# Kernel optimization log

Measured on AMD Instinct MI355X. Metric: run time of the kernel, lower is better.

Reference implementation:

```python
import jax, jax.numpy as jnp
from jax import lax

D_MODEL = 1024
BATCH = 16
SEQ = 256
DEPTH = 2
DEC_BATCH = 2
DEC_SEQ = 4096
PAST_LEN = 512

GRID_W = 64
HEAD_DIM = 64
N_HEADS_A = 16
N_KV_A = 4
WINDOW = 128
BLOCK = 128
N_HEADS_B = 16
WIN_R = 8
WIN_C = 16
D_FF = 2816
CONV_W = 3
ROPE_BASE = 10000.0
EPS = 1e-6
SCALE = HEAD_DIM ** -0.5
N_A = (DEPTH + 1) // 2
N_B = DEPTH // 2


def rmsnorm(x, w):
    xf = x.astype(jnp.float32)
    y = xf * lax.rsqrt(jnp.mean(xf * xf, axis=-1, keepdims=True) + EPS)
    return (y * w.astype(jnp.float32)).astype(x.dtype)


def adaln(cond, w_ada, b_ada):
    m = jax.nn.silu(cond) @ w_ada + b_ada
    return [t[:, None, :] for t in jnp.split(m, 6, axis=-1)]


def modulate(h, shift, scale):
    return h * (1 + scale) + shift


def project_qkv(h, w_qkv, qn, kn, n_heads, n_kv):
    b, l, _ = h.shape
    qkv = h @ w_qkv
    q, k, v = jnp.split(qkv, [n_heads * HEAD_DIM, (n_heads + n_kv) * HEAD_DIM], axis=-1)
    q = rmsnorm(q.reshape(b, l, n_heads, HEAD_DIM), qn)
    k = rmsnorm(k.reshape(b, l, n_kv, HEAD_DIM), kn)
    v = v.reshape(b, l, n_kv, HEAD_DIM)
    return q, k, v


def rope_1d(x, pos):
    half = x.shape[-1] // 2
    freqs = ROPE_BASE ** (-jnp.arange(half, dtype=jnp.float32) / half)
    ang = pos.astype(jnp.float32)[:, None] * freqs[None, :]
    cos = jnp.cos(ang)[:, None, :]
    sin = jnp.sin(ang)[:, None, :]
    xf = x.astype(jnp.float32)
    x1, x2 = xf[..., :half], xf[..., half:]
    return jnp.concatenate([x1 * cos - x2 * sin, x2 * cos + x1 * sin], axis=-1).astype(x.dtype)


def rope_2d(x):
    t = jnp.arange(x.shape[1])
    half = HEAD_DIM // 2
    return jnp.concatenate([rope_1d(x[..., :half], t // GRID_W), rope_1d(x[..., half:], t % GRID_W)], axis=-1)


def context_attention(q, k, v, sink):
    b, lc, h, _ = q.shape
    n_kv = k.shape[2]
    g = h // n_kv
    qg = q.reshape(b, lc, n_kv, g, HEAD_DIM)
    s = jnp.einsum('bqkgd,bckd->bkgqc', qg, k).astype(jnp.float32) * SCALE
    if sink is not None:
        sk = jnp.broadcast_to(sink.astype(jnp.float32).reshape(n_kv, g)[None, :, :, None, None], s.shape[:-1] + (1,))
        s = jnp.concatenate([s, sk], axis=-1)
    p = jax.nn.softmax(s, axis=-1)[..., :lc].astype(v.dtype)
    o = jnp.einsum('bkgqc,bckd->bqkgd', p, v)
    return o.reshape(b, lc, h * HEAD_DIM)


def window_attention_latent(q, k, v, kc, vc, sink):
    b, l, h, _ = q.shape
    n_kv = k.shape[2]
    g = h // n_kv
    lc = kc.shape[1]
    nb = l // BLOCK
    qb = q.reshape(b, nb, BLOCK, n_kv, g, HEAD_DIM)
    pad = ((0, 0), (BLOCK, BLOCK), (0, 0), (0, 0))
    kp = jnp.pad(k, pad).reshape(b, nb + 2, BLOCK, n_kv, HEAD_DIM)
    vp = jnp.pad(v, pad).reshape(b, nb + 2, BLOCK, n_kv, HEAD_DIM)
    kb = jnp.concatenate([kp[:, :-2], kp[:, 1:-1], kp[:, 2:]], axis=2)
    vb = jnp.concatenate([vp[:, :-2], vp[:, 1:-1], vp[:, 2:]], axis=2)
    qpos = jnp.arange(nb)[:, None] * BLOCK + jnp.arange(BLOCK)[None, :]
    kpos = jnp.arange(nb)[:, None] * BLOCK - BLOCK + jnp.arange(3 * BLOCK)[None, :]
    valid = (jnp.abs(qpos[:, :, None] - kpos[:, None, :]) <= WINDOW) & (kpos[:, None, :] >= 0) & (kpos[:, None, :] < l)
    s_loc = jnp.einsum('bnqkgd,bnjkd->bkgnqj', qb, kb).astype(jnp.float32) * SCALE
    s_loc = jnp.where(valid[None, None, None], s_loc, -jnp.inf)
    s_ctx = jnp.einsum('bnqkgd,bckd->bkgnqc', qb, kc).astype(jnp.float32) * SCALE
    s_sink = jnp.broadcast_to(sink.astype(jnp.float32).reshape(n_kv, g)[None, :, :, None, None, None], s_loc.shape[:-1] + (1,))
    p = jax.nn.softmax(jnp.concatenate([s_loc, s_ctx, s_sink], axis=-1), axis=-1)
    p_loc = p[..., :3 * BLOCK].astype(v.dtype)
    p_ctx = p[..., 3 * BLOCK:3 * BLOCK + lc].astype(v.dtype)
    o = jnp.einsum('bkgnqj,bnjkd->bnqkgd', p_loc, vb) + jnp.einsum('bkgnqc,bckd->bnqkgd', p_ctx, vc)
    return o.reshape(b, l, h * HEAD_DIM)


def neighborhood_attention_latent(q, k, v, kc, vc, rpb):
    b, l, h, _ = q.shape
    rows = l // GRID_W
    wr = min(WIN_R, rows)
    r = jnp.arange(rows)
    rs = jnp.clip(r - wr // 2, 0, rows - wr)
    key_rows = rs[:, None] + jnp.arange(wr)[None, :]
    qg = q.reshape(b, rows, GRID_W, h, HEAD_DIM)
    kg = k.reshape(b, rows, GRID_W, h, HEAD_DIM)[:, key_rows]
    vg = v.reshape(b, rows, GRID_W, h, HEAD_DIM)[:, key_rows]
    col = jnp.arange(GRID_W)
    cs = jnp.clip(col - WIN_C // 2, 0, GRID_W - WIN_C)
    col_ok = (col[None, :] >= cs[:, None]) & (col[None, :] < cs[:, None] + WIN_C)
    dr = key_rows - r[:, None]
    dc = jnp.clip(col[None, :] - col[:, None], -(WIN_C - 1), WIN_C - 1)
    bias = rpb.astype(jnp.float32)[:, dr[:, None, :, None] + WIN_R - 1, dc[None, :, None, :] + WIN_C - 1]
    s_loc = jnp.einsum('brqhd,brikhd->bhrqik', qg, kg).astype(jnp.float32) * SCALE + bias[None]
    s_loc = jnp.where(col_ok[None, None, None, :, None, :], s_loc, -jnp.inf)
    s_loc = s_loc.reshape(b, h, rows, GRID_W, wr * GRID_W)
    s_ctx = jnp.einsum('brqhd,bchd->bhrqc', qg, kc).astype(jnp.float32) * SCALE
    p = jax.nn.softmax(jnp.concatenate([s_loc, s_ctx], axis=-1), axis=-1)
    p_loc = p[..., :wr * GRID_W].astype(v.dtype)
    p_ctx = p[..., wr * GRID_W:].astype(v.dtype)
    o = jnp.einsum('bhrqj,brjhd->brqhd', p_loc, vg.reshape(b, rows, wr * GRID_W, h, HEAD_DIM))
    o = o + jnp.einsum('bhrqc,bchd->brqhd', p_ctx, vc)
    return o.reshape(b, l, h * HEAD_DIM)


def conv_ffn(h, w_up, conv_w, conv_b, w_down):
    l = h.shape[1]
    u = h @ w_up
    half = CONV_W // 2
    up = jnp.pad(u, ((0, 0), (half, half), (0, 0)))
    u = sum(up[:, o:o + l] * conv_w[o] for o in range(CONV_W)) + conv_b
    gate, val = jnp.split(u, 2, axis=-1)
    return (jax.nn.silu(gate) * val) @ w_down


def setup_inputs(seed: int = 0) -> dict:
    key = jax.random.key(seed)
    ks = jax.random.split(key, 26)
    f32 = jnp.float32

    def nrm(k, shape, scale):
        return jax.random.normal(k, shape, f32) * scale

    qkv_a = (N_HEADS_A + 2 * N_KV_A) * HEAD_DIM
    qkv_b = 3 * N_HEADS_B * HEAD_DIM
    return {
        'x_prompt': nrm(ks[0], (BATCH, SEQ, D_MODEL), 1.0),
        'x_sample': nrm(ks[1], (DEC_BATCH, DEC_SEQ, D_MODEL), 1.0),
        'cache_k_a': nrm(ks[2], (DEC_BATCH, N_A, PAST_LEN, N_KV_A, HEAD_DIM), 1.0),
        'cache_v_a': nrm(ks[3], (DEC_BATCH, N_A, PAST_LEN, N_KV_A, HEAD_DIM), 1.0),
        'cache_k_b': nrm(ks[4], (DEC_BATCH, N_B, PAST_LEN, N_HEADS_B, HEAD_DIM), 1.0),
        'cache_v_b': nrm(ks[5], (DEC_BATCH, N_B, PAST_LEN, N_HEADS_B, HEAD_DIM), 1.0),
        'c': nrm(ks[6], (DEC_BATCH, D_MODEL), 1.0),
        'c_ctx': nrm(ks[7], (D_MODEL,), 1.0),
        'norm_attn_w': 1.0 + nrm(ks[8], (DEPTH, D_MODEL), 0.05),
        'norm_ffn_w': 1.0 + nrm(ks[9], (DEPTH, D_MODEL), 0.05),
        'w_ada': nrm(ks[10], (DEPTH, D_MODEL, 6 * D_MODEL), D_MODEL ** -0.5),
        'b_ada': nrm(ks[11], (DEPTH, 6 * D_MODEL), 0.02),
        'w_qkv_a': nrm(ks[12], (N_A, D_MODEL, qkv_a), D_MODEL ** -0.5),
        'q_norm_a': 1.0 + nrm(ks[13], (N_A, HEAD_DIM), 0.05),
        'k_norm_a': 1.0 + nrm(ks[14], (N_A, HEAD_DIM), 0.05),
        'sink_a': nrm(ks[15], (N_A, N_HEADS_A), 0.5),
        'w_o_a': nrm(ks[16], (N_A, N_HEADS_A * HEAD_DIM, D_MODEL), (N_HEADS_A * HEAD_DIM) ** -0.5),
        'w_qkv_b': nrm(ks[17], (N_B, D_MODEL, qkv_b), D_MODEL ** -0.5),
        'q_norm_b': 1.0 + nrm(ks[18], (N_B, HEAD_DIM), 0.05),
        'k_norm_b': 1.0 + nrm(ks[19], (N_B, HEAD_DIM), 0.05),
        'rpb_b': nrm(ks[20], (N_B, N_HEADS_B, 2 * WIN_R - 1, 2 * WIN_C - 1), 0.5),
        'w_o_b': nrm(ks[21], (N_B, N_HEADS_B * HEAD_DIM, D_MODEL), (N_HEADS_B * HEAD_DIM) ** -0.5),
        'w_up': nrm(ks[22], (DEPTH, D_MODEL, 2 * D_FF), D_MODEL ** -0.5),
        'conv_w': nrm(ks[23], (DEPTH, CONV_W, 2 * D_FF), 0.5),
        'conv_b': nrm(ks[24], (DEPTH, 2 * D_FF), 0.02),
        'w_down': nrm(ks[25], (DEPTH, D_FF, D_MODEL), D_FF ** -0.5),
    }


def reference(x_prompt, x_sample, cache_k_a, cache_v_a, cache_k_b, cache_v_b, c, c_ctx,
              norm_attn_w, norm_ffn_w, w_ada, b_ada,
              w_qkv_a, q_norm_a, k_norm_a, sink_a, w_o_a,
              w_qkv_b, q_norm_b, k_norm_b, rpb_b, w_o_b,
              w_up, conv_w, conv_b, w_down):
    xp = x_prompt
    xs = x_sample
    new_k_a, new_v_a, new_k_b, new_v_b = [], [], [], []
    for i in range(DEPTH):
        j = i // 2
        mp = adaln(c_ctx[None, :], w_ada[i], b_ada[i])
        ms = adaln(c, w_ada[i], b_ada[i])
        hp = modulate(rmsnorm(xp, norm_attn_w[i]), mp[0], mp[1])
        hs = modulate(rmsnorm(xs, norm_attn_w[i]), ms[0], ms[1])
        if i % 2 == 0:
            q, k, v = project_qkv(hp, w_qkv_a[j], q_norm_a[j], k_norm_a[j], N_HEADS_A, N_KV_A)
            op = context_attention(q, k, v, sink_a[j]) @ w_o_a[j]
            new_k_a.append(k)
            new_v_a.append(v)
            q, k, v = project_qkv(hs, w_qkv_a[j], q_norm_a[j], k_norm_a[j], N_HEADS_A, N_KV_A)
            o_s = window_attention_latent(rope_2d(q), rope_2d(k), v, cache_k_a[:, j], cache_v_a[:, j], sink_a[j]) @ w_o_a[j]
        else:
            q, k, v = project_qkv(hp, w_qkv_b[j], q_norm_b[j], k_norm_b[j], N_HEADS_B, N_HEADS_B)
            op = context_attention(q, k, v, None) @ w_o_b[j]
            new_k_b.append(k)
            new_v_b.append(v)
            q, k, v = project_qkv(hs, w_qkv_b[j], q_norm_b[j], k_norm_b[j], N_HEADS_B, N_HEADS_B)
            o_s = neighborhood_attention_latent(q, k, v, cache_k_b[:, j], cache_v_b[:, j], rpb_b[j]) @ w_o_b[j]
        xp = xp + mp[2] * op
        xs = xs + ms[2] * o_s
        hp = modulate(rmsnorm(xp, norm_ffn_w[i]), mp[3], mp[4])
        hs = modulate(rmsnorm(xs, norm_ffn_w[i]), ms[3], ms[4])
        xp = xp + mp[5] * conv_ffn(hp, w_up[i], conv_w[i], conv_b[i], w_down[i])
        xs = xs + ms[5] * conv_ffn(hs, w_up[i], conv_w[i], conv_b[i], w_down[i])
    return (xp, xs, jnp.stack(new_k_a, axis=1), jnp.stack(new_v_a, axis=1), jnp.stack(new_k_b, axis=1), jnp.stack(new_v_b, axis=1))
```

## Files before the change

kernel.hip:

```cpp
#include <hip/hip_runtime.h>
#include <hip/hip_cooperative_groups.h>
#include <cstdio>
#include <cstdint>
namespace cg = cooperative_groups;
namespace pg8 {
#define PG8_LAS __attribute__((address_space(3)))
typedef unsigned short bf16_t;
typedef short bf16x8 __attribute__((ext_vector_type(8)));
typedef float f32x4 __attribute__((ext_vector_type(4)));
typedef unsigned u32x4 __attribute__((ext_vector_type(4)));
constexpr int BM = 256, BK = 64, HALF = 128, HTB = HALF * BK * 2  , STAGE_BYTES = 8 * HTB, NXCD = 8, WGM = 8;

__host__ __device__ __forceinline__ int lds_byte(int r, int c) { const int st = (r >> 4) * 2 + (c >> 5), rr = r & 15, cc = c & 31, ob = rr * 64 + cc * 2; return st * 1024 + (ob ^ (((ob >> 9) & 1) << 5)); }
__host__ __device__ __forceinline__ void stage_rc(int b, int& R, int& C) { const int st = b / 1024, sb = b % 1024, swz = sb ^ (((sb >> 9) & 1) << 5); R = (st >> 1) * 16 + swz / 64; C = (st & 1) * 32 + (swz % 64) / 2; }
__host__ __device__ __forceinline__ int perm32(int rho) { const int n = rho >> 4, i = rho & 15; return 8 * (i >> 2) + 4 * n + (i & 3); }

struct Unit { int pm, pn; };
struct Gemm { const bf16_t* A; const bf16_t* Bt; int M, N, K; };

struct StaticOrder {
    int nM, nN, nwg, G, c;
    __host__ __device__ void init(int M, int N, int G_, int c_) { nM = M / BM; nN = N / BM; nwg = nM * nN; G = G_; c = c_; }
    __host__ __device__ bool next(int i, Unit& u) const {
        const long L = (long)i * G + c; if (L >= nwg) return false;
// ... 529 lines not shown
        float l = st.l[qb]; l += __shfl_xor(l, 16); l += __shfl_xor(l, 32);
        if (has_sink) l += fast_exp2(sink * LOG2E - st.m[qb]);
        const float inv = 1.0f / l;
        bf16_t* o = O + (size_t)(qrow0 + 16 * qb + fr) * DM + head * 64 + 4 * fq;
#pragma unroll
        for (int dt = 0; dt < 4; ++dt) { const f32x4 v = st.o[qb][dt] * inv; u32x2 w; w.x = cvt_pk_bf16(v[0], v[1]); w.y = cvt_pk_bf16(v[2], v[3]); *(u32x2*)(o + 16 * dt) = w; }
    }
}
__device__ __forceinline__ void attn_phase_a(const bf16_t* Q, const bf16_t* K, const bf16_t* VT, const bf16_t* Kc, const bf16_t* VTc, const float* sinkp, bf16_t* O, int gw, int ngw, int lane) {
    const int fr = lane & 15, fq = lane >> 4;
    for (int t = gw; t < 4096; t += ngw) {
        const int b = t >> 11, rem = t & 2047, kvh = rem >> 9, rem2 = rem & 511, qblk = ((rem2 >> 3) << 1) | (rem2 & 1), g = (rem2 & 7) >> 1;
        const int head = kvh * 4 + g, qpos0 = qblk * 32, seq0 = NCTXROWS + b * 4096, qrow0 = seq0 + qpos0;
        AttnState st; bf16x8 qf[2][2]; KVFrag cur, nxt;
        attn_init(st, qf, Q, qrow0, head, fr, fq);
        const int c0 = qblk - 4 < 0 ? 0 : qblk - 4, c1 = qblk + 4 > 127 ? 127 : qblk + 4;
        const bf16_t* kcp = Kc + (size_t)(b * 512) * 256 + kvh * 64; const bf16_t* vcp = VTc + (size_t)(b * 16 * 4 + kvh) * 2048;
        const bf16_t* klp = K + (size_t)seq0 * 256 + kvh * 64; const bf16_t* vlp = VT + (size_t)((seq0 >> 5) * 4 + kvh) * 2048;
        attn_load(cur, kcp, 256, vcp, fr, fq);
        for (int c = 0; c < 16; ++c) {
            if (c < 15) attn_load(nxt, kcp + (size_t)(32 * (c + 1)) * 256, 256, vcp + (size_t)(c + 1) * 4 * 2048, fr, fq);
            else attn_load(nxt, klp + (size_t)(32 * c0) * 256, 256, vlp + (size_t)c0 * 4 * 2048, fr, fq);
            attn_compute<0>(st, qf, cur, fr, fq, 0, 0, nullptr);
            cur = nxt;
        }
        for (int c = c0; c <= c1; ++c) {
            if (c < c1) attn_load(nxt, klp + (size_t)(32 * (c + 1)) * 256, 256, vlp + (size_t)(c + 1) * 4 * 2048, fr, fq);
            attn_compute<1>(st, qf, cur, fr, fq, 32 * c - qpos0, 0, nullptr);
            cur = nxt;
        }
        attn_finish(st, O, qrow0, head, fr, fq, true, sinkp[head]);
    }
    for (int t = gw; t < 2048; t += ngw) {
        const int b = t >> 7, rem = t & 127, kvh = rem >> 5, rem2 = rem & 31, qblk = ((rem2 >> 3) << 1) | (rem2 & 1), g = (rem2 & 7) >> 1;
        const int head = kvh * 4 + g, qrow0 = b * 256 + qblk * 32;
        AttnState st; bf16x8 qf[2][2]; KVFrag cur, nxt;
        attn_init(st, qf, Q, qrow0, head, fr, fq);
        const bf16_t* kp = K + (size_t)(b * 256) * 256 + kvh * 64; const bf16_t* vp = VT + (size_t)((b * 8) * 4 + kvh) * 2048;
        attn_load(cur, kp, 256, vp, fr, fq);
        for (int c = 0; c < 8; ++c) {
            if (c < 7) attn_load(nxt, kp + (size_t)(32 * (c + 1)) * 256, 256, vp + (size_t)(c + 1) * 4 * 2048, fr, fq);
            attn_compute<0>(st, qf, cur, fr, fq, 0, 0, nullptr);
            cur = nxt;
        }
        attn_finish(st, O, qrow0, head, fr, fq, true, sinkp[head]);
    }
}
__device__ __forceinline__ void attn_phase_b(const bf16_t* Q, const bf16_t* K, const bf16_t* VT, const bf16_t* Kc, const bf16_t* VTc, const float* rpb, bf16_t* O, int gw, int ngw, int lane, LAS float* btab) {
    const int fr = lane & 15, fq = lane >> 4;
    int cur_head = -1;
    for (int t = gw; t < 4096; t += ngw) {
        const int b = t >> 11, rem = t & 2047, head = rem >> 7, qblk = rem & 127, r = qblk >> 1, half = qblk & 1;
        const int seq0 = NCTXROWS + b * 4096, qrow0 = seq0 + qblk * 32;
        if (head != cur_head) { for (int i = lane; i < 465; i += 64) btab[i] = rpb[head * 465 + i] * LOG2E; cur_head = head; asm volatile("s_waitcnt lgkmcnt(0)" ::: "memory"); }
        AttnState st; bf16x8 qf[2][2]; KVFrag cur, nxt;
        attn_init(st, qf, Q, qrow0, head, fr, fq);
        int rs = r - 4; rs = rs < 0 ? 0 : (rs > 56 ? 56 : rs);
        const bf16_t* kcp = Kc + (size_t)(b * 512) * 1024 + head * 64; const bf16_t* vcp = VTc + (size_t)(b * 16 * 16 + head) * 2048;
        const bf16_t* klp = K + (size_t)(seq0 + rs * 64) * 1024 + head * 64; const bf16_t* vlp = VT + (size_t)(((seq0 + rs * 64) >> 5) * 16 + head) * 2048;
        attn_load(cur, kcp, 1024, vcp, fr, fq);
        for (int c = 0; c < 16; ++c) {
            if (c < 15) attn_load(nxt, kcp + (size_t)(32 * (c + 1)) * 1024, 1024, vcp + (size_t)(c + 1) * 16 * 2048, fr, fq);
            else attn_load(nxt, klp, 1024, vlp, fr, fq);
            attn_compute<0>(st, qf, cur, fr, fq, 0, 0, nullptr);
            cur = nxt;
        }
        for (int c = 0; c < 16; ++c) {
            if (c < 15) attn_load(nxt, klp + (size_t)(32 * (c + 1)) * 1024, 1024, vlp + (size_t)(c + 1) * 16 * 2048, fr, fq);
            attn_compute<2>(st, qf, cur, fr, fq, 32 * (c & 1), 32 * half, btab + (rs + (c >> 1) - r + 7) * 31);
            cur = nxt;
        }
        attn_finish(st, O, qrow0, head, fr, fq, false, 0.f);
    }
    for (int t = gw; t < 2048; t += ngw) {
        const int b = t >> 7, rem = t & 127, head = rem >> 3, qblk = rem & 7;
        const int qrow0 = b * 256 + qblk * 32;
        AttnState st; bf16x8 qf[2][2]; KVFrag cur, nxt;
        attn_init(st, qf, Q, qrow0, head, fr, fq);
        const bf16_t* kp = K + (size_t)(b * 256) * 1024 + head * 64; const bf16_t* vp = VT + (size_t)((b * 8) * 16 + head) * 2048;
        attn_load(cur, kp, 1024, vp, fr, fq);
        for (int c = 0; c < 8; ++c) {
            if (c < 7) attn_load(nxt, kp + (size_t)(32 * (c + 1)) * 1024, 1024, vp + (size_t)(c + 1) * 16 * 2048, fr, fq);
            attn_compute<0>(st, qf, cur, fr, fq, 0, 0, nullptr);
            cur = nxt;
        }
        attn_finish(st, O, qrow0, head, fr, fq, false, 0.f);
    }
}


constexpr int KV_LDS_OFF = 16384, KV_BUF_BYTES = 9728, KROW_B = 144, VROW_B = 80, V_OFF = 4608;
__device__ __forceinline__ u32x4 stage_load(const bf16_t* kp, int kld, const bf16_t* vp, int tid) {
    if (tid < 256) return *(const u32x4*)(kp + (size_t)(tid >> 3) * kld + (tid & 7) * 8);
    return *(const u32x4*)(vp + (tid - 256) * 8);
}
__device__ __forceinline__ void stage_store(LAS unsigned char* buf, u32x4 v, int tid) {
    if (tid < 256) *(LAS u32x4*)(buf + (tid >> 3) * KROW_B + (tid & 7) * 16) = v;
    else { const int e = tid - 256; *(LAS u32x4*)(buf + V_OFF + (e >> 2) * VROW_B + (e & 3) * 16) = v; }
}
__device__ __forceinline__ void frag_load(KVFrag& f, const LAS unsigned char* buf, int fr, int fq) {
#pragma unroll
    for (int t = 0; t < 2; ++t)
#pragma unroll
        for (int h2 = 0; h2 < 2; ++h2) f.kf[t][h2] = *(const LAS bf16x8*)(buf + (16 * t + fr) * KROW_B + 64 * h2 + 16 * fq);
#pragma unroll
    for (int dt = 0; dt < 4; ++dt) { const LAS unsigned char* v = buf + V_OFF + (16 * dt + fr) * VROW_B + 8 * fq; const u32x2 lo = *(const LAS u32x2*)v, hi = *(const LAS u32x2*)(v + 32);
        f.vf[dt] = __builtin_bit_cast(bf16x8, ((u32x4){lo.x, lo.y, hi.x, hi.y})); }
}

__device__ __forceinline__ void attn_compute_pair(AttnState& st, const bf16x8 (&qf)[2][2], const LAS unsigned char* ba, const LAS unsigned char* bb, int fr, int fq) {
    bf16x8 pfa[2], pfb[2]; float alpha[2];
    {
        bf16x8 ka[2][2], kb[2][2];
#pragma unroll
        for (int t = 0; t < 2; ++t)
#pragma unroll
            for (int h2 = 0; h2 < 2; ++h2) { ka[t][h2] = *(const LAS bf16x8*)(ba + (16 * t + fr) * KROW_B + 64 * h2 + 16 * fq); kb[t][h2] = *(const LAS bf16x8*)(bb + (16 * t + fr) * KROW_B + 64 * h2 + 16 * fq); }
#pragma unroll
        for (int qb = 0; qb < 2; ++qb) {
            const f32x4 z = (f32x4){0.f, 0.f, 0.f, 0.f};
            f32x4 s0 = MFMA16(ka[0][0], qf[qb][0], z); s0 = MFMA16(ka[0][1], qf[qb][1], s0);
            f32x4 s1 = MFMA16(ka[1][0], qf[qb][0], z); s1 = MFMA16(ka[1][1], qf[qb][1], s1);
            f32x4 s2 = MFMA16(kb[0][0], qf[qb][0], z); s2 = MFMA16(kb[0][1], qf[qb][1], s2);
            f32x4 s3 = MFMA16(kb[1][0], qf[qb][0], z); s3 = MFMA16(kb[1][1], qf[qb][1], s3);
            float sv[16];
#pragma unroll
            for (int j = 0; j < 4; ++j) { sv[j] = s0[j] * SCL2; sv[4 + j] = s1[j] * SCL2; sv[8 + j] = s2[j] * SCL2; sv[12 + j] = s3[j] * SCL2; }
            float cmax = sv[0];
#pragma unroll
            for (int j = 1; j < 16; ++j) cmax = fmaxf(cmax, sv[j]);
            cmax = fmaxf(cmax, __shfl_xor(cmax, 16)); cmax = fmaxf(cmax, __shfl_xor(cmax, 32));
            const float mnew = fmaxf(st.m[qb], cmax);
            alpha[qb] = fast_exp2(st.m[qb] - mnew);
            st.m[qb] = mnew;
            float p[16]; float ps = 0.f;
#pragma unroll
            for (int j = 0; j < 16; ++j) { p[j] = fast_exp2(sv[j] - mnew); ps += p[j]; }
            st.l[qb] = st.l[qb] * alpha[qb] + ps;
            u32x4 pa, pb;
            pa.x = cvt_pk_bf16(p[0], p[1]); pa.y = cvt_pk_bf16(p[2], p[3]); pa.z = cvt_pk_bf16(p[4], p[5]); pa.w = cvt_pk_bf16(p[6], p[7]);
            pb.x = cvt_pk_bf16(p[8], p[9]); pb.y = cvt_pk_bf16(p[10], p[11]); pb.z = cvt_pk_bf16(p[12], p[13]); pb.w = cvt_pk_bf16(p[14], p[15]);
            pfa[qb] = __builtin_bit_cast(bf16x8, pa); pfb[qb] = __builtin_bit_cast(bf16x8, pb);
        }
    }
#pragma unroll
    for (int dt = 0; dt < 4; ++dt) {
        const LAS unsigned char* va = ba + V_OFF + (16 * dt + fr) * VROW_B + 8 * fq; const LAS unsigned char* vb_ = bb + V_OFF + (16 * dt + fr) * VROW_B + 8 * fq;
        const u32x2 alo = *(const LAS u32x2*)va, ahi = *(const LAS u32x2*)(va + 32), blo = *(const LAS u32x2*)vb_, bhi = *(const LAS u32x2*)(vb_ + 32);
        const bf16x8 vfa = __builtin_bit_cast(bf16x8, ((u32x4){alo.x, alo.y, ahi.x, ahi.y})), vfb = __builtin_bit_cast(bf16x8, ((u32x4){blo.x, blo.y, bhi.x, bhi.y}));
#pragma unroll
        for (int qb = 0; qb < 2; ++qb) { st.o[qb][dt] = st.o[qb][dt] * alpha[qb]; st.o[qb][dt] = MFMA16(vfa, pfa[qb], st.o[qb][dt]); st.o[qb][dt] = MFMA16(vfb, pfb[qb], st.o[qb][dt]); }
    }
}
__device__ __forceinline__ void attn_pairs(AttnState& st, const bf16x8 (&qf)[2][2], const bf16_t* kp, int kld, const bf16_t* vp, int vstride, int NP, bool has_next, const bf16_t* kp2, const bf16_t* vp2,
                                           LAS unsigned char* kvb, int tid, int fr, int fq) {
    u32x4 sr0 = stage_load(kp, kld, vp, tid), sr1 = stage_load(kp + (size_t)32 * kld, kld, vp + vstride, tid);
    stage_store(kvb, sr0, tid); stage_store(kvb + KV_BUF_BYTES, sr1, tid);
    __syncthreads();
    for (int sp = 0; sp < NP; ++sp) {
        const bool more = sp + 1 < NP;
        if (more) { sr0 = stage_load(kp + (size_t)(32 * (2 * sp + 2)) * kld, kld, vp + (size_t)(2 * sp + 2) * vstride, tid); sr1 = stage_load(kp + (size_t)(32 * (2 * sp + 3)) * kld, kld, vp + (size_t)(2 * sp + 3) * vstride, tid); }
        else if (has_next) sr0 = stage_load(kp2, kld, vp2, tid);
        const LAS unsigned char* buf = kvb + (sp & 1) * 2 * KV_BUF_BYTES;
        attn_compute_pair(st, qf, buf, buf + KV_BUF_BYTES, fr, fq);
        LAS unsigned char* nb_ = kvb + ((sp + 1) & 1) * 2 * KV_BUF_BYTES;
        if (more) { stage_store(nb_, sr0, tid); stage_store(nb_ + KV_BUF_BYTES, sr1, tid); }
        else if (has_next) stage_store(nb_, sr0, tid);
        __syncthreads();
    }
}
__device__ __forceinline__ void attn_groups_a(const bf16_t* Q, const bf16_t* K, const bf16_t* VT, const bf16_t* Kc, const bf16_t* VTc, const float* sinkp, bf16_t* O, int vb, int nb, int tid, LAS unsigned char* lds) {
    const int lane = tid & 63, wave = __builtin_amdgcn_readfirstlane(tid >> 6), fr = lane & 15, fq = lane >> 4;
    LAS unsigned char* kvb = lds + KV_LDS_OFF;
    for (int g = vb; g < 512; g += nb) {
        const int t = g * 8 + wave;
        const int b = t >> 11, rem = t & 2047, kvh = rem >> 9, rem2 = rem & 511, qp = rem2 >> 3, qblk = (qp << 1) | (rem2 & 1), gh = (rem2 & 7) >> 1;
        const int head = kvh * 4 + gh, qpos0 = qblk * 32, seq0 = NCTXROWS + b * 4096, qrow0 = seq0 + qpos0;
        const int cmin = 2 * qp - 4 < 0 ? 0 : 2 * qp - 4, cmax = 2 * qp + 5 > 127 ? 127 : 2 * qp + 5, nsteps = 16 + (cmax - cmin + 1);
        AttnState st; bf16x8 qf[2][2]; KVFrag f;
        attn_init(st, qf, Q, qrow0, head, fr, fq);
        const bf16_t* kcp = Kc + (size_t)(b * 512) * 256 + kvh * 64; const bf16_t* vcp = VTc + (size_t)(b * 16 * 4 + kvh) * 2048;
        const bf16_t* klp = K + (size_t)seq0 * 256 + kvh * 64; const bf16_t* vlp = VT + (size_t)((seq0 >> 5) * 4 + kvh) * 2048;
        attn_pairs(st, qf, kcp, 256, vcp, 4 * 2048, 8, true, klp + (size_t)(32 * cmin) * 256, vlp + (size_t)cmin * 4 * 2048, kvb, tid, fr, fq);
        { const int nloc = nsteps - 16; u32x4 sr;
        for (int i = 0; i < nloc; ++i) { const int c = cmin + i;
            if (i + 1 < nloc) sr = stage_load(klp + (size_t)(32 * (c + 1)) * 256, 256, vlp + (size_t)(c + 1) * 4 * 2048, tid);
            if (c >= qblk - 4 && c <= qblk + 4) { frag_load(f, kvb + (i & 1) * 2 * KV_BUF_BYTES, fr, fq); attn_compute<1>(st, qf, f, fr, fq, 32 * c - qpos0, 0, nullptr); }
            if (i + 1 < nloc) stage_store(kvb + ((i + 1) & 1) * 2 * KV_BUF_BYTES, sr, tid);
            __syncthreads(); } }
        attn_finish(st, O, qrow0, head, fr, fq, true, sinkp[head]);
    }
    for (int g = vb; g < 256; g += nb) {
        const int t = g * 8 + wave;
        const int b = t >> 7, rem = t & 127, kvh = rem >> 5, rem2 = rem & 31, qblk = ((rem2 >> 3) << 1) | (rem2 & 1), gh = (rem2 & 7) >> 1;
        const int head = kvh * 4 + gh, qrow0 = b * 256 + qblk * 32;
        AttnState st; bf16x8 qf[2][2]; KVFrag f;
        attn_init(st, qf, Q, qrow0, head, fr, fq);
        const bf16_t* kp = K + (size_t)(b * 256) * 256 + kvh * 64; const bf16_t* vp = VT + (size_t)((b * 8) * 4 + kvh) * 2048;
        attn_pairs(st, qf, kp, 256, vp, 4 * 2048, 4, false, kp, vp, kvb, tid, fr, fq);
        attn_finish(st, O, qrow0, head, fr, fq, true, sinkp[head]);
    }
}
__device__ __forceinline__ void attn_groups_b(const bf16_t* Q, const bf16_t* K, const bf16_t* VT, const bf16_t* Kc, const bf16_t* VTc, const float* rpb, bf16_t* O, int vb, int nb, int tid, LAS unsigned char* lds) {
    const int lane = tid & 63, wave = __builtin_amdgcn_readfirstlane(tid >> 6), fr = lane & 15, fq = lane >> 4;
    LAS unsigned char* kvb = lds + KV_LDS_OFF;
    LAS float* btab = (LAS float*)(lds + wave * 2048);
    for (int g = vb; g < 512; g += nb) {
        const int b = g >> 8, head = (g >> 4) & 15, r0 = 4 * (g & 15), qblk = 2 * r0 + wave, r = r0 + (wave >> 1), half = wave & 1;
        const int seq0 = NCTXROWS + b * 4096, qrow0 = seq0 + qblk * 32;
        for (int i = lane; i < 465; i += 64) btab[i] = rpb[head * 465 + i] * LOG2E;
        int rmin = r0 - 4; rmin = rmin < 0 ? 0 : (rmin > 56 ? 56 : rmin);
        int rmax = r0 - 1; rmax = (rmax < 0 ? 0 : (rmax > 56 ? 56 : rmax)) + 7;
        int rs = r - 4; rs = rs < 0 ? 0 : (rs > 56 ? 56 : rs);
        const int nsteps = 16 + 2 * (rmax - rmin + 1);
        AttnState st; bf16x8 qf[2][2]; KVFrag f;
        attn_init(st, qf, Q, qrow0, head, fr, fq);
        const bf16_t* kcp = Kc + (size_t)(b * 512) * 1024 + head * 64; const bf16_t* vcp = VTc + (size_t)(b * 16 * 16 + head) * 2048;
        const bf16_t* klp = K + (size_t)(seq0 + rmin * 64) * 1024 + head * 64; const bf16_t* vlp = VT + (size_t)(((seq0 + rmin * 64) >> 5) * 16 + head) * 2048;
        attn_pairs(st, qf, kcp, 1024, vcp, 16 * 2048, 8, true, klp, vlp, kvb, tid, fr, fq);
        { const int nloc = nsteps - 16; u32x4 sr;
        for (int i = 0; i < nloc; ++i) { const int kr = rmin + (i >> 1);
            if (i + 1 < nloc) sr = stage_load(klp + (size_t)(32 * (i + 1)) * 1024, 1024, vlp + (size_t)(i + 1) * 16 * 2048, tid);
            if (kr >= rs && kr <= rs + 7) { frag_load(f, kvb + (i & 1) * 2 * KV_BUF_BYTES, fr, fq); attn_compute<2>(st, qf, f, fr, fq, 32 * (i & 1), 32 * half, btab + (kr - r + 7) * 31); }
            if (i + 1 < nloc) stage_store(kvb + ((i + 1) & 1) * 2 * KV_BUF_BYTES, sr, tid);
            __syncthreads(); } }
        attn_finish(st, O, qrow0, head, fr, fq, false, 0.f);
    }
    for (int g = vb; g < 256; g += nb) {
        const int b = g >> 4, head = g & 15, qblk = wave;
        const int qrow0 = b * 256 + qblk * 32;
        AttnState st; bf16x8 qf[2][2]; KVFrag f;
        attn_init(st, qf, Q, qrow0, head, fr, fq);
        const bf16_t* kp = K + (size_t)(b * 256) * 1024 + head * 64; const bf16_t* vp = VT + (size_t)((b * 8) * 16 + head) * 2048;
        attn_pairs(st, qf, kp, 1024, vp, 16 * 2048, 4, false, kp, vp, kvb, tid, fr, fq);
        attn_finish(st, O, qrow0, head, fr, fq, false, 0.f);
    }
}

__device__ __forceinline__ void transpose_item(const float* W, int K, int N, bf16_t* WT, int kb, int nb, int dst_n0, LAS float* scr, int lane) {
    const int k0 = 64 * kb, n0 = 32 * nb;
#pragma unroll 8
    for (int i = 0; i < 32; ++i) { const int kk = 2 * i + (lane >> 5); scr[kk * 33 + (lane & 31)] = W[(size_t)(k0 + kk) * N + n0 + (lane & 31)]; }
    asm volatile("s_waitcnt lgkmcnt(0)" ::: "memory");
    const int c = lane & 7;
#pragma unroll
    for (int j = 0; j < 4; ++j) { const int n = (lane >> 3) + 8 * j; const LAS float* s = scr + (8 * c) * 33 + n;
        u32x4 o; o.x = cvt_pk_bf16(s[0 * 33], s[1 * 33]); o.y = cvt_pk_bf16(s[2 * 33], s[3 * 33]); o.z = cvt_pk_bf16(s[4 * 33], s[5 * 33]); o.w = cvt_pk_bf16(s[6 * 33], s[7 * 33]);
        *(u32x4*)(WT + (size_t)(dst_n0 + n) * K + k0 + 8 * c) = o; }
    asm volatile("s_waitcnt lgkmcnt(0)" ::: "memory");
}
__device__ __forceinline__ int up_perm(int o) { return o < DFF ? 256 * (o / 128) + (o % 128) : 256 * ((o - DFF) / 128) + 128 + ((o - DFF) % 128); }
__device__ __forceinline__ int qkv_perm(int o) { return (o & ~255) + 128 * ((o >> 5) & 1) + 32 * ((o >> 6) & 3); }

__device__ __forceinline__ void prologue(const Args& a, LAS unsigned char* lds, int tid, int lane, int wave) {
    unsigned char* ws = a.ws;
    const int G = gridDim.x, bx = blockIdx.x;
    {
        LAS float* sc = (LAS float*)lds;
        LAS float* red = (LAS float*)(lds + 16384);
        bool have = false;
        for (int it = bx; it < 192; it += G) {
            if (!have) { for (int k = tid; k < 3072; k += NTHR) { const int cnd = k >> 10, kk = k & 1023; const float x = cnd == 0 ? a.in[7][kk] : a.in[6][(cnd - 1) * 1024 + kk]; sc[k] = silu_f(x); } have = true; }
            __syncthreads();
            const int l = it / 96, n0 = (it % 96) * 64;
            const float* W = a.in[10] + (size_t)l * 1024 * 6144 + n0;
            const int c4 = tid & 15, ks = tid >> 4;
            f32x4 a0 = (f32x4){0.f, 0.f, 0.f, 0.f}, a1 = a0, a2 = a0;
#pragma unroll 8
            for (int kk = 0; kk < 32; ++kk) { const int k = ks * 32 + kk; const f32x4 w = *(const f32x4*)(W + (size_t)k * 6144 + 4 * c4);
                a0 += w * sc[k]; a1 += w * sc[1024 + k]; a2 += w * sc[2048 + k]; }
#pragma unroll
            for (int j = 0; j < 4; ++j) { red[(ks * 3 + 0) * 64 + 4 * c4 + j] = a0[j]; red[(ks * 3 + 1) * 64 + 4 * c4 + j] = a1[j]; red[(ks * 3 + 2) * 64 + 4 * c4 + j] = a2[j]; }
            __syncthreads();
            if (tid < 192) { const int cnd = tid >> 6, col = tid & 63; float s = 0.f;
#pragma unroll 8
                for (int q = 0; q < 32; ++q) s += red[(q * 3 + cnd) * 64 + col];
                ((float*)(ws + WS_MOD))[(l * 3 + cnd) * 6144 + n0 + col] = s + a.in[11][l * 6144 + n0 + col]; }
        }
        __syncthreads();
    }
    const int gw = bx * NWAVES + wave, NGW = G * NWAVES;
    const size_t gt = (size_t)bx * NTHR + tid, NT = (size_t)G * NTHR;
    if (gt < 1024) { const int pos = (int)gt >> 4, f = (int)gt & 15; const float freq = exp2f(-(float)f * (13.287712379549449f / 16.0f)); const float ang = (float)pos * freq;
        float* rp = (float*)(ws + WS_ROPE); rp[2 * gt] = cosf(ang); rp[2 * gt + 1] = sinf(ang); }
    {
        LAS float* scr = (LAS float*)(lds + wave * 16384);
        constexpr int I_QA = 16 * 48, I_QB = 16 * 96, I_O = 16 * 32, I_UP = 16 * 176, I_DN = 44 * 32;
        constexpr int NITEMS = I_QA + I_QB + 2 * I_O + 2 * I_UP + 2 * I_DN;
        for (int it = gw; it < NITEMS; it += NGW) {
            int r = it;
            if (r < I_QA) { const int kb = r / 48, nb = r % 48; transpose_item(a.in[12], 1024, 1536, (bf16_t*)(ws + WS_WQKVA), kb, nb, qkv_perm(32 * nb), scr, lane); continue; } r -= I_QA;
            if (r < I_QB) { const int kb = r / 96, nb = r % 96; transpose_item(a.in[17], 1024, 3072, (bf16_t*)(ws + WS_WQKVB), kb, nb, qkv_perm(32 * nb), scr, lane); continue; } r -= I_QB;
            if (r < I_O) { const int kb = r / 32, nb = r % 32; transpose_item(a.in[16], 1024, 1024, (bf16_t*)(ws + WS_WOA), kb, nb, 32 * nb, scr, lane); continue; } r -= I_O;
            if (r < I_O) { const int kb = r / 32, nb = r % 32; transpose_item(a.in[21], 1024, 1024, (bf16_t*)(ws + WS_WOB), kb, nb, 32 * nb, scr, lane); continue; } r -= I_O;
            if (r < 2 * I_UP) { const int l = r / I_UP; r -= l * I_UP; const int kb = r / 176, nb = r % 176;
                transpose_item(a.in[22] + (size_t)l * 1024 * 5632, 1024, 5632, (bf16_t*)(ws + (l ? WS_WUP1 : WS_WUP0)), kb, nb, up_perm(32 * nb), scr, lane); continue; } r -= 2 * I_UP;
            { const int l = r / I_DN; r -= l * I_DN; const int kb = r / 32, nb = r % 32;
                transpose_item(a.in[25] + (size_t)l * 2816 * 1024, 2816, 1024, (bf16_t*)(ws + (l ? WS_WDN1 : WS_WDN0)), kb, nb, 32 * nb, scr, lane); }
        }
    }
    {
        bf16_t* kca = (bf16_t*)(ws + WS_KCA); bf16_t* kcb = (bf16_t*)(ws + WS_KCB); bf16_t* vca = (bf16_t*)(ws + WS_VTCA); bf16_t* vcb = (bf16_t*)(ws + WS_VTCB);
        for (size_t i = gt; i < 262144; i += NT) kca[i] = (bf16_t)f2bf(a.in[2][i]);
        for (size_t i = gt; i < 1048576; i += NT) kcb[i] = (bf16_t)f2bf(a.in[4][i]);
        for (size_t i = gt; i < 262144; i += NT) { const int tt = (int)i & 31, d = ((int)i >> 5) & 63, kvh = ((int)i >> 11) & 3, c = ((int)i >> 13) & 15, b = (int)i >> 17;
            vca[i] = (bf16_t)f2bf(a.in[3][((size_t)(b * 512 + c * 32 + tt) * 4 + kvh) * 64 + d]); }
        for (size_t i = gt; i < 1048576; i += NT) { const int tt = (int)i & 31, d = ((int)i >> 5) & 63, kvh = ((int)i >> 11) & 15, c = ((int)i >> 15) & 15, b = (int)i >> 19;
            vcb[i] = (bf16_t)f2bf(a.in[5][((size_t)(b * 512 + c * 32 + tt) * 16 + kvh) * 64 + d]); }
    }
}
__device__ __forceinline__ void norm_mod_phase(const float* xa, const float* xb, const float* nw, const float* shift, const float* scale, bf16_t* H, int gw, int ngw, int lane) {
    for (int row0 = gw; row0 < MTOK; row0 += 2 * ngw) {
        const int row1 = row0 + ngw; const bool two = row1 < MTOK; const int rowb = two ? row1 : row0;
        const float* xr0 = row0 < NCTXROWS ? xa + (size_t)row0 * DM : xb + (size_t)(row0 - NCTXROWS) * DM;
        const float* xr1 = rowb < NCTXROWS ? xa + (size_t)rowb * DM : xb + (size_t)(rowb - NCTXROWS) * DM;
        const int cond0 = row0 < NCTXROWS ? 0 : 1 + ((row0 - NCTXROWS) >> 12), cond1 = rowb < NCTXROWS ? 0 : 1 + ((rowb - NCTXROWS) >> 12);
        f32x4 v0[4], v1[4]; float s0 = 0.f, s1 = 0.f;
#pragma unroll
        for (int j = 0; j < 4; ++j) { v0[j] = *(const f32x4*)(xr0 + 4 * (lane + 64 * j)); v1[j] = *(const f32x4*)(xr1 + 4 * (lane + 64 * j)); }
#pragma unroll
        for (int j = 0; j < 4; ++j) { const f32x4 t0 = v0[j] * v0[j], t1 = v1[j] * v1[j]; s0 += (t0[0] + t0[1]) + (t0[2] + t0[3]); s1 += (t1[0] + t1[1]) + (t1[2] + t1[3]); }
#pragma unroll
        for (int o = 1; o < 64; o <<= 1) { s0 += __shfl_xor(s0, o); s1 += __shfl_xor(s1, o); }
        const float r0 = rsqrtf(s0 * (1.0f / DM) + EPSN), r1 = rsqrtf(s1 * (1.0f / DM) + EPSN);
#pragma unroll
        for (int j = 0; j < 4; ++j) { const int col = 4 * (lane + 64 * j);
            const f32x4 w = *(const f32x4*)(nw + col);
            const f32x4 sc0 = *(const f32x4*)(scale + cond0 * 6144 + col), sh0 = *(const f32x4*)(shift + cond0 * 6144 + col);
            const f32x4 y0 = (v0[j] * r0 * w) * (sc0 + 1.0f) + sh0;
            u32x2 o0; o0.x = cvt_pk_bf16(y0[0], y0[1]); o0.y = cvt_pk_bf16(y0[2], y0[3]);
            *(u32x2*)(H + (size_t)row0 * DM + col) = o0;
            if (two) { const f32x4 sc1 = *(const f32x4*)(scale + cond1 * 6144 + col), sh1 = *(const f32x4*)(shift + cond1 * 6144 + col);
                const f32x4 y1 = (v1[j] * r1 * w) * (sc1 + 1.0f) + sh1;
                u32x2 o1; o1.x = cvt_pk_bf16(y1[0], y1[1]); o1.y = cvt_pk_bf16(y1[2], y1[3]);
                *(u32x2*)(H + (size_t)row1 * DM + col) = o1; } }
    }
}
__device__ __forceinline__ void conv_act_phase(const bf16_t* U, const float* cw, const float* cb, bf16_t* ACT, size_t gt, size_t nt) {
    for (size_t item = gt; item < (size_t)384 * 352; item += nt) {
        const int rb = (int)(item / 352), fg = (int)(item % 352), r0 = rb * 32, f0 = fg * 8;
        const int pos0 = r0 < NCTXROWS ? (r0 & 255) : (r0 & 4095), L = r0 < NCTXROWS ? 256 : 4096;
        const bool has_prev = pos0 > 0, has_next = pos0 + 32 < L;
        float wg[3][8], wv[3][8], bg[8], bv[8];
#pragma unroll
        for (int o = 0; o < 3; ++o)
#pragma unroll
            for (int j = 0; j < 8; ++j) { wg[o][j] = cw[o * DUP + f0 + j]; wv[o][j] = cw[o * DUP + DFF + f0 + j]; }
#pragma unroll
        for (int j = 0; j < 8; ++j) { bg[j] = cb[f0 + j]; bv[j] = cb[DFF + f0 + j]; }
        const u32x4 z4 = (u32x4){0u, 0u, 0u, 0u};
        const bf16_t* up = U + (size_t)r0 * DUP + f0;
        u32x4 gp = z4, vp = z4, gc, vc, gn, vn;
        if (has_prev) { gp = *(const u32x4*)(up - DUP); vp = *(const u32x4*)(up - DUP + DFF); }
        gc = *(const u32x4*)up; vc = *(const u32x4*)(up + DFF);
        for (int r = 0; r < 32; ++r) {
            gn = z4; vn = z4;
            if (r < 31 || has_next) { gn = *(const u32x4*)(up + (size_t)(r + 1) * DUP); vn = *(const u32x4*)(up + (size_t)(r + 1) * DUP + DFF); }
            float res[8];
#pragma unroll
            for (int q = 0; q < 4; ++q) {
                const float g0 = wg[0][2 * q] * bflo(gp[q]) + wg[1][2 * q] * bflo(gc[q]) + wg[2][2 * q] * bflo(gn[q]) + bg[2 * q];
                const float g1 = wg[0][2 * q + 1] * bfhi(gp[q]) + wg[1][2 * q + 1] * bfhi(gc[q]) + wg[2][2 * q + 1] * bfhi(gn[q]) + bg[2 * q + 1];
                const float v0 = wv[0][2 * q] * bflo(vp[q]) + wv[1][2 * q] * bflo(vc[q]) + wv[2][2 * q] * bflo(vn[q]) + bv[2 * q];
                const float v1 = wv[0][2 * q + 1] * bfhi(vp[q]) + wv[1][2 * q + 1] * bfhi(vc[q]) + wv[2][2 * q + 1] * bfhi(vn[q]) + bv[2 * q + 1];
                res[2 * q] = silu_f(g0) * v0; res[2 * q + 1] = silu_f(g1) * v1;
            }
            u32x4 o; o.x = cvt_pk_bf16(res[0], res[1]); o.y = cvt_pk_bf16(res[2], res[3]); o.z = cvt_pk_bf16(res[4], res[5]); o.w = cvt_pk_bf16(res[6], res[7]);
            *(u32x4*)(ACT + (size_t)(r0 + r) * DFF + f0) = o;
            gp = gc; vp = vc; gc = gn; vc = vn;
        }
    }
}

__global__ void __launch_bounds__(NTHR, 2) mk_fwd(Args a) {
    extern __shared__ __attribute__((aligned(16))) unsigned char lds_raw[];
    cg::grid_group grid = cg::this_grid();
    LAS unsigned char* lds = (LAS unsigned char*)lds_raw;
    const int tid = threadIdx.x, lane = tid & 63, wave = __builtin_amdgcn_readfirstlane(tid >> 6);
    const int G = gridDim.x, bx = blockIdx.x;
    const int gw = bx * NWAVES + wave, NGW = G * NWAVES;
    const size_t gt = (size_t)bx * NTHR + tid, NT = (size_t)G * NTHR;
    unsigned char* ws = a.ws;
    float* out = a.out;
    bf16_t* H = (bf16_t*)(ws + WS_H); bf16_t* ACT = (bf16_t*)(ws + WS_ACT); bf16_t* U = (bf16_t*)(ws + WS_U);
    bf16_t* Qb = (bf16_t*)(ws + WS_Q); bf16_t* Kb = (bf16_t*)(ws + WS_K); bf16_t* VTb = (bf16_t*)(ws + WS_VT); bf16_t* Ob = (bf16_t*)(ws + WS_O);
    const float* rope = (const float*)(ws + WS_ROPE);

// ... 95 lines not shown
```

Baseline: 1.149 ms.

## Process latent window/neighbourhood KV tiles in pairs per barrier with masked pair compute

The latent-token loops of both attention mixers now stage and consume two 32-key tiles per iteration instead of one. A new templated masked pair-compute routine applies the sliding-window mask or the 2-D neighbourhood mask plus relative bias. This halves the number of __syncthreads and loop iterations and feeds larger MFMA batches per softmax update. The cost is that in mixer B, waves outside the row window now run a fully masked pair computation instead of skipping it, and mixer A computes whole pairs even when only one tile is in range.

```diff
diff --git a/kernel.hip b/kernel.hip
--- a/kernel.hip
+++ b/kernel.hip
@@ -705,7 +705,73 @@
         for (int qb = 0; qb < 2; ++qb) { st.o[qb][dt] = st.o[qb][dt] * alpha[qb]; st.o[qb][dt] = MFMA16(vfa, pfa[qb], st.o[qb][dt]); st.o[qb][dt] = MFMA16(vfb, pfb[qb], st.o[qb][dt]); }
     }
 }
-__device__ __forceinline__ void attn_pairs(AttnState& st, const bf16x8 (&qf)[2][2], const bf16_t* kp, int kld, const bf16_t* vp, int vstride, int NP, bool has_next, const bf16_t* kp2, const bf16_t* vp2,
+template <int MASK>
+__device__ __forceinline__ void attn_compute_pair_m(AttnState& st, const bf16x8 (&qf)[2][2], const LAS unsigned char* ba, const LAS unsigned char* bb, int fr, int fq, int mk0a, int mk0b, int mk1, const LAS float* bias) {
+    bf16x8 pfa[2], pfb[2]; float alpha[2];
+    {
+        bf16x8 ka[2][2], kb[2][2];
+#pragma unroll
+        for (int t = 0; t < 2; ++t)
+#pragma unroll
+            for (int h2 = 0; h2 < 2; ++h2) { ka[t][h2] = *(const LAS bf16x8*)(ba + (16 * t + fr) * KROW_B + 64 * h2 + 16 * fq); kb[t][h2] = *(const LAS bf16x8*)(bb + (16 * t + fr) * KROW_B + 64 * h2 + 16 * fq); }
+#pragma unroll
+        for (int qb = 0; qb < 2; ++qb) {
+            const f32x4 z = (f32x4){0.f, 0.f, 0.f, 0.f};
+            f32x4 s0 = MFMA16(ka[0][0], qf[qb][0], z); s0 = MFMA16(ka[0][1], qf[qb][1], s0);
+            f32x4 s1 = MFMA16(ka[1][0], qf[qb][0], z); s1 = MFMA16(ka[1][1], qf[qb][1], s1);
+            f32x4 s2 = MFMA16(kb[0][0], qf[qb][0], z); s2 = MFMA16(kb[0][1], qf[qb][1], s2);
+            f32x4 s3 = MFMA16(kb[1][0], qf[qb][0], z); s3 = MFMA16(kb[1][1], qf[qb][1], s3);
+            float sv[16];
+#pragma unroll
+            for (int j = 0; j < 4; ++j) { sv[j] = s0[j] * SCL2; sv[4 + j] = s1[j] * SCL2; sv[8 + j] = s2[j] * SCL2; sv[12 + j] = s3[j] * SCL2; }
+            if (MASK == 1) {
+#pragma unroll
+                for (int h = 0; h < 2; ++h) { const int d0 = (h ? mk0b : mk0a) + 4 * fq - 16 * qb - fr;
+#pragma unroll
+                    for (int t = 0; t < 2; ++t)
+#pragma unroll
+                        for (int j = 0; j < 4; ++j) { const int df = d0 + 16 * t + j; if (df > 128 || df < -128) sv[8 * h + 4 * t + j] = -INFINITY; } }
+            }
+            if (MASK == 2) {
+                const int qc = mk1 + 16 * qb + fr; int cs = qc - 8; cs = cs < 0 ? 0 : (cs > 48 ? 48 : cs);
+#pragma unroll
+                for (int h = 0; h < 2; ++h)
+#pragma unroll
+                    for (int t = 0; t < 2; ++t)
+#pragma unroll
+                        for (int j = 0; j < 4; ++j) { const int kc = (h ? mk0b : mk0a) + 16 * t + 4 * fq + j; const bool ok = (kc >= cs) && (kc < cs + 16);
+                            int bi = kc - qc + 15; bi = bi < 0 ? 0 : (bi > 30 ? 30 : bi);
+                            const float bv = bias[bi];
+                            sv[8 * h + 4 * t + j] = ok ? sv[8 * h + 4 * t + j] + bv : -INFINITY; }
+            }
+            float cmax = sv[0];
+#pragma unroll
+            for (int j = 1; j < 16; ++j) cmax = fmaxf(cmax, sv[j]);
+            cmax = fmaxf(cmax, __shfl_xor(cmax, 16)); cmax = fmaxf(cmax, __shfl_xor(cmax, 32));
+            const float mnew = fmaxf(st.m[qb], cmax);
+            const float msafe = (mnew == -INFINITY) ? 0.f : mnew;
+            alpha[qb] = fast_exp2(st.m[qb] - msafe);
+            st.m[qb] = mnew;
+            float p[16]; float ps = 0.f;
+#pragma unroll
+            for (int j = 0; j < 16; ++j) { p[j] = fast_exp2(sv[j] - msafe); ps += p[j]; }
+            st.l[qb] = st.l[qb] * alpha[qb] + ps;
+            u32x4 pa, pb;
+            pa.x = cvt_pk_bf16(p[0], p[1]); pa.y = cvt_pk_bf16(p[2], p[3]); pa.z = cvt_pk_bf16(p[4], p[5]); pa.w = cvt_pk_bf16(p[6], p[7]);
+            pb.x = cvt_pk_bf16(p[8], p[9]); pb.y = cvt_pk_bf16(p[10], p[11]); pb.z = cvt_pk_bf16(p[12], p[13]); pb.w = cvt_pk_bf16(p[14], p[15]);
+            pfa[qb] = __builtin_bit_cast(bf16x8, pa); pfb[qb] = __builtin_bit_cast(bf16x8, pb);
+        }
+    }
+#pragma unroll
+    for (int dt = 0; dt < 4; ++dt) {
+        const LAS unsigned char* va = ba + V_OFF + (16 * dt + fr) * VROW_B + 8 * fq; const LAS unsigned char* vb_ = bb + V_OFF + (16 * dt + fr) * VROW_B + 8 * fq;
+        const u32x2 alo = *(const LAS u32x2*)va, ahi = *(const LAS u32x2*)(va + 32), blo = *(const LAS u32x2*)vb_, bhi = *(const LAS u32x2*)(vb_ + 32);
+        const bf16x8 vfa = __builtin_bit_cast(bf16x8, ((u32x4){alo.x, alo.y, ahi.x, ahi.y})), vfb = __builtin_bit_cast(bf16x8, ((u32x4){blo.x, blo.y, bhi.x, bhi.y}));
+#pragma unroll
+        for (int qb = 0; qb < 2; ++qb) { st.o[qb][dt] = st.o[qb][dt] * alpha[qb]; st.o[qb][dt] = MFMA16(vfa, pfa[qb], st.o[qb][dt]); st.o[qb][dt] = MFMA16(vfb, pfb[qb], st.o[qb][dt]); }
+    }
+}
+__device__ __forceinline__ void attn_pairs(AttnState& st, const bf16x8 (&qf)[2][2], const bf16_t* kp, int kld, const bf16_t* vp, int vstride, int NP, bool has_next, const bf16_t* kp2, const bf16_t* vp2, const bf16_t* kp3, const bf16_t* vp3,
                                            LAS unsigned char* kvb, int tid, int fr, int fq) {
     u32x4 sr0 = stage_load(kp, kld, vp, tid), sr1 = stage_load(kp + (size_t)32 * kld, kld, vp + vstride, tid);
     stage_store(kvb, sr0, tid); stage_store(kvb + KV_BUF_BYTES, sr1, tid);
@@ -713,12 +779,12 @@
     for (int sp = 0; sp < NP; ++sp) {
         const bool more = sp + 1 < NP;
         if (more) { sr0 = stage_load(kp + (size_t)(32 * (2 * sp + 2)) * kld, kld, vp + (size_t)(2 * sp + 2) * vstride, tid); sr1 = stage_load(kp + (size_t)(32 * (2 * sp + 3)) * kld, kld, vp + (size_t)(2 * sp + 3) * vstride, tid); }
-        else if (has_next) sr0 = stage_load(kp2, kld, vp2, tid);
+        else if (has_next) { sr0 = stage_load(kp2, kld, vp2, tid); sr1 = stage_load(kp3, kld, vp3, tid); }
         const LAS unsigned char* buf = kvb + (sp & 1) * 2 * KV_BUF_BYTES;
         attn_compute_pair(st, qf, buf, buf + KV_BUF_BYTES, fr, fq);
         LAS unsigned char* nb_ = kvb + ((sp + 1) & 1) * 2 * KV_BUF_BYTES;
         if (more) { stage_store(nb_, sr0, tid); stage_store(nb_ + KV_BUF_BYTES, sr1, tid); }
-        else if (has_next) stage_store(nb_, sr0, tid);
+        else if (has_next) { stage_store(nb_, sr0, tid); stage_store(nb_ + KV_BUF_BYTES, sr1, tid); }
         __syncthreads();
     }
 }
@@ -734,13 +800,22 @@
         attn_init(st, qf, Q, qrow0, head, fr, fq);
         const bf16_t* kcp = Kc + (size_t)(b * 512) * 256 + kvh * 64; const bf16_t* vcp = VTc + (size_t)(b * 16 * 4 + kvh) * 2048;
         const bf16_t* klp = K + (size_t)seq0 * 256 + kvh * 64; const bf16_t* vlp = VT + (size_t)((seq0 >> 5) * 4 + kvh) * 2048;
-        attn_pairs(st, qf, kcp, 256, vcp, 4 * 2048, 8, true, klp + (size_t)(32 * cmin) * 256, vlp + (size_t)cmin * 4 * 2048, kvb, tid, fr, fq);
-        { const int nloc = nsteps - 16; u32x4 sr;
-        for (int i = 0; i < nloc; ++i) { const int c = cmin + i;
-            if (i + 1 < nloc) sr = stage_load(klp + (size_t)(32 * (c + 1)) * 256, 256, vlp + (size_t)(c + 1) * 4 * 2048, tid);
-            if (c >= qblk - 4 && c <= qblk + 4) { frag_load(f, kvb + (i & 1) * 2 * KV_BUF_BYTES, fr, fq); attn_compute<1>(st, qf, f, fr, fq, 32 * c - qpos0, 0, nullptr); }
-            if (i + 1 < nloc) stage_store(kvb + ((i + 1) & 1) * 2 * KV_BUF_BYTES, sr, tid);
-            __syncthreads(); } }
+        {
+            const int np = (cmax - cmin + 2) >> 1;
+#define A_KP(c) (klp + (size_t)(32 * ((c) > 127 ? 127 : (c))) * 256)
+#define A_VP(c) (vlp + (size_t)((c) > 127 ? 127 : (c)) * 4 * 2048)
+            attn_pairs(st, qf, kcp, 256, vcp, 4 * 2048, 8, true, A_KP(cmin), A_VP(cmin), A_KP(cmin + 1), A_VP(cmin + 1), kvb, tid, fr, fq);
+            u32x4 sr0, sr1;
+            for (int p = 0; p < np; ++p) { const int ca = cmin + 2 * p, cb = ca + 1;
+                if (p + 1 < np) { sr0 = stage_load(A_KP(ca + 2), 256, A_VP(ca + 2), tid); sr1 = stage_load(A_KP(ca + 3), 256, A_VP(ca + 3), tid); }
+                const LAS unsigned char* buf = kvb + (p & 1) * 2 * KV_BUF_BYTES;
+                if (!(cb < qblk - 4 || ca > qblk + 4)) attn_compute_pair_m<1>(st, qf, buf, buf + KV_BUF_BYTES, fr, fq, 32 * ca - qpos0, 32 * cb - qpos0, 0, nullptr);
+                LAS unsigned char* nb_ = kvb + ((p + 1) & 1) * 2 * KV_BUF_BYTES;
+                if (p + 1 < np) { stage_store(nb_, sr0, tid); stage_store(nb_ + KV_BUF_BYTES, sr1, tid); }
+                __syncthreads(); }
+#undef A_KP
+#undef A_VP
+        }
         attn_finish(st, O, qrow0, head, fr, fq, true, sinkp[head]);
     }
     for (int g = vb; g < 256; g += nb) {
@@ -750,7 +825,7 @@
         AttnState st; bf16x8 qf[2][2]; KVFrag f;
         attn_init(st, qf, Q, qrow0, head, fr, fq);
         const bf16_t* kp = K + (size_t)(b * 256) * 256 + kvh * 64; const bf16_t* vp = VT + (size_t)((b * 8) * 4 + kvh) * 2048;
-        attn_pairs(st, qf, kp, 256, vp, 4 * 2048, 4, false, kp, vp, kvb, tid, fr, fq);
+        attn_pairs(st, qf, kp, 256, vp, 4 * 2048, 4, false, kp, vp, kp, vp, kvb, tid, fr, fq);
         attn_finish(st, O, qrow0, head, fr, fq, true, sinkp[head]);
     }
 }
@@ -770,13 +845,19 @@
         attn_init(st, qf, Q, qrow0, head, fr, fq);
         const bf16_t* kcp = Kc + (size_t)(b * 512) * 1024 + head * 64; const bf16_t* vcp = VTc + (size_t)(b * 16 * 16 + head) * 2048;
         const bf16_t* klp = K + (size_t)(seq0 + rmin * 64) * 1024 + head * 64; const bf16_t* vlp = VT + (size_t)(((seq0 + rmin * 64) >> 5) * 16 + head) * 2048;
-        attn_pairs(st, qf, kcp, 1024, vcp, 16 * 2048, 8, true, klp, vlp, kvb, tid, fr, fq);
-        { const int nloc = nsteps - 16; u32x4 sr;
-        for (int i = 0; i < nloc; ++i) { const int kr = rmin + (i >> 1);
-            if (i + 1 < nloc) sr = stage_load(klp + (size_t)(32 * (i + 1)) * 1024, 1024, vlp + (size_t)(i + 1) * 16 * 2048, tid);
-            if (kr >= rs && kr <= rs + 7) { frag_load(f, kvb + (i & 1) * 2 * KV_BUF_BYTES, fr, fq); attn_compute<2>(st, qf, f, fr, fq, 32 * (i & 1), 32 * half, btab + (kr - r + 7) * 31); }
-            if (i + 1 < nloc) stage_store(kvb + ((i + 1) & 1) * 2 * KV_BUF_BYTES, sr, tid);
-            __syncthreads(); } }
+        {
+            const int np = rmax - rmin + 1;
+            attn_pairs(st, qf, kcp, 1024, vcp, 16 * 2048, 8, true, klp, vlp, klp + (size_t)32 * 1024, vlp + (size_t)16 * 2048, kvb, tid, fr, fq);
+            u32x4 sr0, sr1;
+            for (int p = 0; p < np; ++p) { const int kr = rmin + p;
+                if (p + 1 < np) { sr0 = stage_load(klp + (size_t)(64 * (p + 1)) * 1024, 1024, vlp + (size_t)(2 * p + 2) * 16 * 2048, tid); sr1 = stage_load(klp + (size_t)(64 * (p + 1) + 32) * 1024, 1024, vlp + (size_t)(2 * p + 3) * 16 * 2048, tid); }
+                const LAS unsigned char* buf = kvb + (p & 1) * 2 * KV_BUF_BYTES;
+                if (kr >= rs && kr <= rs + 7) attn_compute_pair_m<2>(st, qf, buf, buf + KV_BUF_BYTES, fr, fq, 0, 32, 32 * half, btab + (kr - r + 7) * 31);
+                else attn_compute_pair_m<1>(st, qf, buf, buf + KV_BUF_BYTES, fr, fq, 1000000, 1000000, 0, nullptr);
+                LAS unsigned char* nb_ = kvb + ((p + 1) & 1) * 2 * KV_BUF_BYTES;
+                if (p + 1 < np) { stage_store(nb_, sr0, tid); stage_store(nb_ + KV_BUF_BYTES, sr1, tid); }
+                __syncthreads(); }
+        }
         attn_finish(st, O, qrow0, head, fr, fq, false, 0.f);
     }
     for (int g = vb; g < 256; g += nb) {
@@ -785,7 +866,7 @@
         AttnState st; bf16x8 qf[2][2]; KVFrag f;
         attn_init(st, qf, Q, qrow0, head, fr, fq);
         const bf16_t* kp = K + (size_t)(b * 256) * 1024 + head * 64; const bf16_t* vp = VT + (size_t)((b * 8) * 16 + head) * 2048;
-        attn_pairs(st, qf, kp, 1024, vp, 16 * 2048, 4, false, kp, vp, kvb, tid, fr, fq);
+        attn_pairs(st, qf, kp, 1024, vp, 16 * 2048, 4, false, kp, vp, kp, vp, kvb, tid, fr, fq);
         attn_finish(st, O, qrow0, head, fr, fq, false, 0.f);
     }
 }
```

New measurement: 1.121 ms. 2.4% less time.
